# Performance work log

Hardware: AMD Instinct MI355X
Metric: run time of the kernel (lower is better)

## Reference

```python
"""Hybrid bidirectional encoder layer (Hymba-style parallel head groups), one shared weight set applied to two request groups.

Per layer (sandwich RMSNorm + adaLN shift/scale/gate from a per-sequence conditioning vector c):
  x <- x + 1/2 * gate1 * RMSNorm_post(SwiGLU_1(mod(RMSNorm_pre(x))))
  x <- x + gate2 * RMSNorm_post(W_out [PoolMixer(z_pool) | BiRWKV7(z_rwkv)]),  z = mod(RMSNorm_pre(x)) @ W_in
  x <- x + 1/2 * gate3 * RMSNorm_post(SwiGLU_2(mod(RMSNorm_pre(x))))
Inputs: x_prompt (BATCH, SEQ, D_MODEL), x_sample (DEC_BATCH, DEC_SEQ, D_MODEL),
        c_prompt (BATCH, D_MODEL), c_sample (DEC_BATCH, D_MODEL), weights with leading DEPTH axis.
Outputs: (y_prompt (BATCH, SEQ, D_MODEL), y_sample (DEC_BATCH, DEC_SEQ, D_MODEL)).
"""
import jax, jax.numpy as jnp
from jax import lax

D_MODEL = 1024
BATCH = 8
SEQ = 4096
DEPTH = 1
DEC_BATCH = 8
DEC_SEQ = 8192

D_POOL = D_MODEL // 2
D_RWKV = D_MODEL - D_POOL
POOL_WINDOWS = (2, 4, 8, 16)
N_POOL_GROUPS = len(POOL_WINDOWS)
POOL_GROUP = D_POOL // N_POOL_GROUPS
HEAD_DIM = 64
N_HEADS = D_RWKV // HEAD_DIM
R_DECAY = 64
R_AAA = 64
R_GATE = 160
N_DIR = 2
D_FF = 2816
P_RWKV = 3 * D_RWKV + N_DIR * R_DECAY + N_DIR * R_AAA + R_GATE
P_IN = D_POOL + P_RWKV
N_MOD = 9
RMS_EPS = 1e-6
GN_EPS = 64e-5
L2_EPS = 1e-12


def rmsnorm(x, g):
    x32 = x.astype(jnp.float32)
    y = x32 * lax.rsqrt(jnp.mean(x32 * x32, axis=-1, keepdims=True) + RMS_EPS) * g.astype(jnp.float32)
    return y.astype(x.dtype)


def modulate(h, shift, scale):
    return h * (1 + scale) + shift


def swiglu(h, w1, w3, w2):
    return (jax.nn.silu(h @ w1) * (h @ w3)) @ w2


def token_shift(z, mu):
    prev = jnp.pad(z[:, :-1], ((0, 0), (1, 0), (0, 0)))
    nxt = jnp.pad(z[:, 1:], ((0, 0), (0, 1), (0, 0)))
    return z + (0.5 * (prev + nxt) - z) * mu


def pool_mixer(z, pool_w, pool_scale):
    B, T, _ = z.shape
    z = z.astype(jnp.float32)
    cs = jnp.concatenate([jnp.zeros((B, 1, D_POOL), jnp.float32), jnp.cumsum(z, axis=1)], axis=1)
    t = jnp.arange(T)
    outs = []
    for gi, win in enumerate(POOL_WINDOWS):
        sl = slice(gi * POOL_GROUP, (gi + 1) * POOL_GROUP)
        lo = jnp.clip(t - win // 2, 0, T)
        hi = jnp.clip(t + win // 2, 0, T)
        csg = cs[..., sl]
        wsum = jnp.take(csg, hi, axis=1) - jnp.take(csg, lo, axis=1)
        count = (hi - lo).astype(jnp.float32)[None, :, None]
        outs.append(wsum / count - z[..., sl])
    p = jnp.stack(outs, axis=2)
    p = jnp.einsum('btgc,gcd->btgd', p, pool_w.astype(jnp.float32))
    return p.reshape(B, T, D_POOL) * pool_scale.astype(jnp.float32)


def wkv_scan(r, decay, k, v, kk, a, reverse):
    B, T, H, N = r.shape
    xs = tuple(jnp.moveaxis(t_, 1, 0) for t_ in (r, decay, k, v, -kk, kk * a))

    def step(S, inp):
        r_t, w_t, k_t, v_t, na_t, b_t = inp
        sa = jnp.einsum('bhvk,bhk->bhv', S, na_t)
        S = S * w_t[:, :, None, :] + sa[..., None] * b_t[:, :, None, :] + v_t[..., None] * k_t[:, :, None, :]
        y = jnp.einsum('bhvk,bhk->bhv', S, r_t)
        return S, y

    S0 = jnp.zeros((B, H, N, N), jnp.float32)
    _, y = lax.scan(step, S0, xs, reverse=reverse)
    return jnp.moveaxis(y, 0, 1)


def rwkv7_mixer(z, w0, w2, a0, a2, g2, k_k, k_a, r_k, lnx_g, lnx_b):
    B, T, _ = z.shape
    f32 = jnp.float32
    z = z.astype(f32)
    hd = lambda t_: t_.reshape(t_.shape[:-1] + (N_HEADS, HEAD_DIM))
    r = hd(z[..., 0:D_RWKV])
    k = hd(z[..., D_RWKV:2 * D_RWKV])
    v = hd(z[..., 2 * D_RWKV:3 * D_RWKV])
    o = 3 * D_RWKV
    zw = (z[..., o:o + R_DECAY], z[..., o + R_DECAY:o + 2 * R_DECAY])
    o += 2 * R_DECAY
    za = (z[..., o:o + R_AAA], z[..., o + R_AAA:o + 2 * R_AAA])
    o += 2 * R_AAA
    zg = z[..., o:o + R_GATE]
    kkh = hd(k_k.astype(f32))
    kah = hd(k_a.astype(f32))
    rkh = hd(r_k.astype(f32))
    kk = k * kkh
    kk = kk / jnp.maximum(jnp.sqrt(jnp.sum(kk * kk, axis=-1, keepdims=True)), L2_EPS)
    ys = []
    bonus = []
    for d in range(N_DIR):
        w_log = -jax.nn.softplus(-(w0[d].astype(f32) + jnp.tanh(zw[d]) @ w2[d].astype(f32))) - 0.5
        decay = hd(jnp.exp(-jnp.exp(w_log)))
        a = hd(jax.nn.sigmoid(a0[d].astype(f32) + za[d] @ a2[d].astype(f32)))
        k_d = k * (1 + (a - 1) * kah)
        ys.append(wkv_scan(r, decay, k_d, v, kk, a, reverse=(d == 1)))
        bonus.append(jnp.sum(r * k_d * rkh, axis=-1, keepdims=True) * v)
    y = ys[0] + ys[1]
    mean = jnp.mean(y, axis=-1, keepdims=True)
    var = jnp.mean(jnp.square(y - mean), axis=-1, keepdims=True)
    y = (y - mean) * lax.rsqrt(var + GN_EPS) * hd(lnx_g.astype(f32)) + hd(lnx_b.astype(f32))
    g = jax.nn.sigmoid(zg) @ g2.astype(f32)
    return (y + bonus[0] + bonus[1]).reshape(B, T, D_RWKV) * g


def encoder_layer(x, c, ada_w, ada_b, n1_pre, n1_post, f1_w1, f1_w3, f1_w2,
                  nm_pre, nm_post, w_in, shift_mu, pool_w, pool_scale,
                  w0, w2, a0, a2, g2, k_k, k_a, r_k, lnx_g, lnx_b, w_out,
                  n2_pre, n2_post, f2_w1, f2_w3, f2_w2):
    B = x.shape[0]
    mod = (jax.nn.silu(c) @ ada_w + ada_b).reshape(B, N_MOD, D_MODEL)[:, :, None, :]
    h = modulate(rmsnorm(x, n1_pre), mod[:, 0], mod[:, 1])
    x = x + 0.5 * mod[:, 2] * rmsnorm(swiglu(h, f1_w1, f1_w3, f1_w2), n1_post)
    h = modulate(rmsnorm(x, nm_pre), mod[:, 3], mod[:, 4])
    z = h @ w_in
    zp = z[..., :D_POOL]
    zr = token_shift(z[..., D_POOL:], shift_mu)
    m = jnp.concatenate([pool_mixer(zp, pool_w, pool_scale),
                         rwkv7_mixer(zr, w0, w2, a0, a2, g2, k_k, k_a, r_k, lnx_g, lnx_b)], axis=-1)
    m = m.astype(x.dtype) @ w_out
    x = x + mod[:, 5] * rmsnorm(m, nm_post)
    h = modulate(rmsnorm(x, n2_pre), mod[:, 6], mod[:, 7])
    x = x + 0.5 * mod[:, 8] * rmsnorm(swiglu(h, f2_w1, f2_w3, f2_w2), n2_post)
    return x


def encoder_trunk(x, c, params):
    for i in range(DEPTH):
        x = encoder_layer(x, c, *[p[i] for p in params])
    return x


def setup_inputs(seed: int = 0) -> dict:
    key = jax.random.key(seed)
    ks = iter(jax.random.split(key, 48))
    f32 = jnp.float32
    nrm = lambda shape, scale: scale * jax.random.normal(next(ks), shape, f32)
    L, D, F = DEPTH, D_MODEL, D_FF
    return {
        "x_prompt": nrm((BATCH, SEQ, D), 1.0),
        "x_sample": nrm((DEC_BATCH, DEC_SEQ, D), 1.0),
        "c_prompt": nrm((BATCH, D), 1.0),
        "c_sample": nrm((DEC_BATCH, D), 1.0),
        "ada_w": nrm((L, D, N_MOD * D), 0.5 * D ** -0.5),
        "ada_b": nrm((L, N_MOD * D), 0.01),
        "n1_pre": 1.0 + nrm((L, D), 0.05),
        "n1_post": 1.0 + nrm((L, D), 0.05),
        "f1_w1": nrm((L, D, F), D ** -0.5),
        "f1_w3": nrm((L, D, F), D ** -0.5),
        "f1_w2": nrm((L, F, D), F ** -0.5),
        "nm_pre": 1.0 + nrm((L, D), 0.05),
        "nm_post": 1.0 + nrm((L, D), 0.05),
        "w_in": nrm((L, D, P_IN), D ** -0.5),
        "shift_mu": jax.random.uniform(next(ks), (L, P_RWKV), f32),
        "pool_w": nrm((L, N_POOL_GROUPS, POOL_GROUP, POOL_GROUP), POOL_GROUP ** -0.5),
        "pool_scale": 1.0 + nrm((L, D_POOL), 0.1),
        "w0": -1.0 + nrm((L, N_DIR, D_RWKV), 0.5),
        "w2": nrm((L, N_DIR, R_DECAY, D_RWKV), R_DECAY ** -0.5),
        "a0": nrm((L, N_DIR, D_RWKV), 0.5),
        "a2": nrm((L, N_DIR, R_AAA, D_RWKV), 0.5 * R_AAA ** -0.5),
        "g2": nrm((L, R_GATE, D_RWKV), R_GATE ** -0.5),
        "k_k": 0.85 + nrm((L, D_RWKV), 0.05),
        "k_a": 1.0 + nrm((L, D_RWKV), 0.05),
        "r_k": nrm((L, D_RWKV), 0.5),
        "lnx_g": 1.0 + nrm((L, D_RWKV), 0.05),
        "lnx_b": nrm((L, D_RWKV), 0.01),
        "w_out": nrm((L, D, D), D ** -0.5),
        "n2_pre": 1.0 + nrm((L, D), 0.05),
        "n2_post": 1.0 + nrm((L, D), 0.05),
        "f2_w1": nrm((L, D, F), D ** -0.5),
        "f2_w3": nrm((L, D, F), D ** -0.5),
        "f2_w2": nrm((L, F, D), F ** -0.5),
    }


def reference(x_prompt, x_sample, c_prompt, c_sample, ada_w, ada_b, n1_pre, n1_post, f1_w1, f1_w3, f1_w2,
              nm_pre, nm_post, w_in, shift_mu, pool_w, pool_scale,
              w0, w2, a0, a2, g2, k_k, k_a, r_k, lnx_g, lnx_b, w_out,
              n2_pre, n2_post, f2_w1, f2_w3, f2_w2):
    params = (ada_w, ada_b, n1_pre, n1_post, f1_w1, f1_w3, f1_w2,
              nm_pre, nm_post, w_in, shift_mu, pool_w, pool_scale,
              w0, w2, a0, a2, g2, k_k, k_a, r_k, lnx_g, lnx_b, w_out,
              n2_pre, n2_post, f2_w1, f2_w3, f2_w2)
    y_prompt = encoder_trunk(x_prompt, c_prompt, params)
    y_sample = encoder_trunk(x_sample, c_sample, params)
    return (y_prompt, y_sample)
```

## Files before the change

kernel.hip:

```cpp
#include <hip/hip_runtime.h>
#include <hip/hip_cooperative_groups.h>
#include <cstdio>
namespace cg = cooperative_groups;

#ifndef ONE_LAUNCH
#define ONE_LAUNCH 1
#endif

typedef unsigned short bf16_t;
typedef short bf16x8 __attribute__((ext_vector_type(8)));
typedef float f32x4 __attribute__((ext_vector_type(4)));
typedef float f32x2 __attribute__((ext_vector_type(2)));
typedef unsigned u32x2 __attribute__((ext_vector_type(2)));
#define LAS __attribute__((address_space(3)))

constexpr int D = 1024, FF = 2816, NTOK = 98304, NPROMPT = 32768, ZLD = 2560, PINW = 2464;
constexpr int NTHR = 512;
constexpr int SMEM_BYTES = 162320;

struct Params {
  const float *x_prompt, *x_sample, *c_prompt, *c_sample, *ada_w, *ada_b, *n1_pre, *n1_post, *f1_w1, *f1_w3, *f1_w2,
      *nm_pre, *nm_post, *w_in, *shift_mu, *pool_w, *pool_scale, *w0, *w2, *a0, *a2, *g2, *k_k, *k_a, *r_k, *lnx_g, *lnx_b,
      *w_out, *n2_pre, *n2_post, *f2_w1, *f2_w3, *f2_w2;
  float* out;
  char* ws;
};
#define PREF const __attribute__((address_space(4))) Params&
constexpr size_t al256(size_t b) { return (b + 255) & ~(size_t)255; }
constexpr size_t OFF_W13A = 0;
constexpr size_t OFF_W13B = OFF_W13A + al256((size_t)2 * FF * D * 2);
constexpr size_t OFF_W2A = OFF_W13B + al256((size_t)2 * FF * D * 2);
constexpr size_t OFF_W2B = OFF_W2A + al256((size_t)D * FF * 2);
constexpr size_t OFF_WINT = OFF_W2B + al256((size_t)D * FF * 2);
constexpr size_t OFF_WOUTT = OFF_WINT + al256((size_t)ZLD * D * 2);
constexpr size_t OFF_MOD = OFF_WOUTT + al256((size_t)D * D * 2);
constexpr size_t OFF_SBON = OFF_MOD + al256((size_t)16 * 9216 * 4);
constexpr size_t OFF_RH = OFF_SBON + al256((size_t)NTOK * 16 * 4);
constexpr size_t OFF_RY = OFF_RH + al256((size_t)NTOK * D * 2);
constexpr size_t OFF_RU = OFF_RY + al256((size_t)NTOK * D * 2);
constexpr size_t OFF_ALORA = OFF_RU + al256((size_t)NTOK * FF * 2);
constexpr size_t OFF_BAR = OFF_ALORA + al256((size_t)NTOK * 256 * 2);
constexpr size_t WS_NEED = OFF_BAR + 16384;
#define P_W13A ((bf16_t*)(p.ws + OFF_W13A))
#define P_W13B ((bf16_t*)(p.ws + OFF_W13B))
#define P_W2A ((bf16_t*)(p.ws + OFF_W2A))
#define P_W2B ((bf16_t*)(p.ws + OFF_W2B))
#define P_WINT ((bf16_t*)(p.ws + OFF_WINT))
#define P_WOUTT ((bf16_t*)(p.ws + OFF_WOUTT))
#define P_MOD ((float*)(p.ws + OFF_MOD))
#define P_SBON ((float*)(p.ws + OFF_SBON))
#define P_RH ((bf16_t*)(p.ws + OFF_RH))
#define P_RY ((bf16_t*)(p.ws + OFF_RY))
#define P_RU ((bf16_t*)(p.ws + OFF_RU))
#define P_ALORA ((bf16_t*)(p.ws + OFF_ALORA))

typedef __bf16 bf16x2_t __attribute__((ext_vector_type(2)));
__device__ __forceinline__ unsigned cvt_pk_bf16(float lo, float hi) {
  f32x2 v = {lo, hi};
  bf16x2_t b = __builtin_convertvector(v, bf16x2_t);
  return __builtin_bit_cast(unsigned, b);
}
__device__ __forceinline__ float bf_lo(unsigned u) { return __uint_as_float(u << 16); }
__device__ __forceinline__ float bf_hi(unsigned u) { return __uint_as_float(u & 0xffff0000u); }
__device__ __forceinline__ float bf2f(bf16_t b) { return __uint_as_float(((unsigned)b) << 16); }
__device__ __forceinline__ void unpack8(uint4 v, float* o) {
  o[0] = bf_lo(v.x); o[1] = bf_hi(v.x); o[2] = bf_lo(v.y); o[3] = bf_hi(v.y);
  o[4] = bf_lo(v.z); o[5] = bf_hi(v.z); o[6] = bf_lo(v.w); o[7] = bf_hi(v.w);
}
__device__ __forceinline__ uint4 pack8(const float* o) {
  uint4 v; v.x = cvt_pk_bf16(o[0], o[1]); v.y = cvt_pk_bf16(o[2], o[3]); v.z = cvt_pk_bf16(o[4], o[5]); v.w = cvt_pk_bf16(o[6], o[7]);
  return v;
}
__device__ __forceinline__ float sigmoidf_(float x) { return __builtin_amdgcn_rcpf(1.f + __expf(-x)); }
template <int CTRL> __device__ __forceinline__ float dpp_f(float x) {
  return __int_as_float(__builtin_amdgcn_update_dpp(0, __float_as_int(x), CTRL, 0xf, 0xf, false));
}
__device__ __forceinline__ float row16_sum(float x) {
  x += dpp_f<0x128>(x); x += dpp_f<0x124>(x); x += dpp_f<0x122>(x); x += dpp_f<0x121>(x);
  return x;
}
template <class T> __device__ __forceinline__ T sel(bool c, T a, T b) { return c ? a : b; }
__device__ __forceinline__ int opaque_tid_w(int wid) {
  int l;
  asm volatile("v_mbcnt_lo_u32_b32 %0, -1, 0\n\tv_mbcnt_hi_u32_b32 %0, -1, %0" : "=v"(l));
  return wid * 64 + l;
}
#define opaque_tid() opaque_tid_w(wid_u)
__device__ __forceinline__ float wave_sum(float v) {
  v = row16_sum(v);
  const float a = __int_as_float(__builtin_amdgcn_readlane(__float_as_int(v), 0)), b = __int_as_float(__builtin_amdgcn_readlane(__float_as_int(v), 16));
  const float c = __int_as_float(__builtin_amdgcn_readlane(__float_as_int(v), 32)), d = __int_as_float(__builtin_amdgcn_readlane(__float_as_int(v), 48));
  return (a + b) + (c + d);
}
__device__ __forceinline__ float quad_sum(float x) { x += dpp_f<0xB1>(x); x += dpp_f<0x4E>(x); return x; }
__device__ __forceinline__ int seq_start(int s) { return s < 8 ? s * 4096 : NPROMPT + (s - 8) * 8192; }
// ... 444 lines not shown
        for (int q = 0; q < 8; ++q) acc[i][q] += v[q];
      }
      if (r == HALF + i) {
#pragma unroll
        for (int q = 0; q < 8; ++q) zc[i][q] = v[q];
      }
    }
  }
#pragma unroll
  for (int i = 0; i < 4; ++i) {
    const int ti = tbase + i;
    const float ic = 1.f / (float)(min(ti + HALF, T) - max(ti - HALF, 0));
    float o[8];
#pragma unroll
    for (int q = 0; q < 8; ++q) o[q] = acc[i][q] * ic - zc[i][q];
    *(uint4*)(mo + (size_t)(row_base + i) * D + c0) = pack8(o);
  }
}
__device__ __forceinline__ void pool_tile(const bf16_t* __restrict__ z, bf16_t* __restrict__ mo, int tile, int tid) {
  const int row0 = tile * 32;
  int s, t0, T;
  row_seq(row0, s, t0, T);
  const int oc = tid >> 3, seg = tid & 7, c0 = oc * 8, grp = __builtin_amdgcn_readfirstlane(oc >> 4);
  const int rb = row0 + seg * 4, tb = t0 + seg * 4;
  if (grp == 0) pool_seg<1>(z, mo, rb, tb, T, c0);
  else if (grp == 1) pool_seg<2>(z, mo, rb, tb, T, c0);
  else if (grp == 2) pool_seg<4>(z, mo, rb, tb, T, c0);
  else pool_seg<8>(z, mo, rb, tb, T, c0);
}

struct Raw16 { uint4 c0, c1, p0, p1, n0, n1; };
__device__ __forceinline__ void load_raw16(Raw16& r, const bf16_t* __restrict__ z, int row, int t, int T, int col) {
  const bf16_t* pz = z + (unsigned)(row * ZLD + col);
  r.c0 = *(const uint4*)pz; r.c1 = *(const uint4*)(pz + 8);
  r.p0 = make_uint4(0, 0, 0, 0); r.p1 = r.p0; r.n0 = r.p0; r.n1 = r.p0;
  if (t > 0) { r.p0 = *(const uint4*)(pz - ZLD); r.p1 = *(const uint4*)(pz - ZLD + 8); }
  if (t < T - 1) { r.n0 = *(const uint4*)(pz + ZLD); r.n1 = *(const uint4*)(pz + ZLD + 8); }
}
__device__ __forceinline__ void shift16(const Raw16& r, const float* c1, const float* c2, float* o) {
  float c[16], pv[16], nx[16];
  unpack8(r.c0, c); unpack8(r.c1, c + 8); unpack8(r.p0, pv); unpack8(r.p1, pv + 8); unpack8(r.n0, nx); unpack8(r.n1, nx + 8);
#pragma unroll
  for (int q = 0; q < 16; ++q) o[q] = c[q] * c1[q] + (pv[q] + nx[q]) * c2[q];
}
__device__ __forceinline__ bf16x8 ldfrag(const bf16_t* base, int stride, int row0, int k0, int fr, int fq) {
  return *reinterpret_cast<const bf16x8*>(base + (row0 + fr) * stride + k0 + fq * 8);
}
__device__ __forceinline__ uint2 pack4(f32x4 v) { uint2 u; u.x = cvt_pk_bf16(v[0], v[1]); u.y = cvt_pk_bf16(v[2], v[3]); return u; }
#define MFMA16(a, b, c) __builtin_amdgcn_mfma_f32_16x16x32_bf16(a, b, c, 0, 0, 0)

constexpr int CS_NAB = 0, CS_NAK = 4096, CS_NBRT = 8192, CS_NKRT = 10752, CS_QT = 13312, CS_W = 15872, CS_Z = 20992, CS_GT = 26112,
              CS_RYT = 35328, CS_VN = 39936;
constexpr int CS_AT = 49152, CS_RT = CS_AT + 4608, CS_BT = CS_RT + 4608, CS_KT = CS_BT + 4608, CS_BB = 67584, CS_KB = CS_BB + 5120,
              CS_VT = CS_KB + 5120, CS_ATT = 82944, CS_PL = 92160, CS_SBF = 92416, CS_PRIV = 110848, CS_CST = 143616, CS_BL = 145920;

__device__ __forceinline__ void lds_barrier() {
  asm volatile("s_waitcnt lgkmcnt(0)" ::: "memory");
  __builtin_amdgcn_s_barrier();
  asm volatile("" ::: "memory");
}
template <int Q> __device__ __forceinline__ float quad_bcast(float x) { return dpp_f<Q * 0x55>(x); }

template <int S0> __device__ __forceinline__ void solve_steps(float (&x)[8], const float* nab, int seg) {
  if constexpr (S0 < 32) {
    const float xs = quad_bcast<(S0 >> 3)>(x[S0 & 7]);
    const f32x4 n0 = *(const f32x4*)(nab + S0 * 32 + seg * 8), n1 = *(const f32x4*)(nab + S0 * 32 + seg * 8 + 4);
    x[0] += xs * n0[0]; x[1] += xs * n0[1]; x[2] += xs * n0[2]; x[3] += xs * n0[3];
    x[4] += xs * n1[0]; x[5] += xs * n1[1]; x[6] += xs * n1[2]; x[7] += xs * n1[3];
    solve_steps<S0 + 1>(x, nab, seg);
  }
}

template <int S0> __device__ __forceinline__ void solve16(float (&x)[8], const float* nb) {
  if constexpr (S0 < 16) {
    const float xs = (S0 >> 3) ? dpp_f<0xF5>(x[S0 & 7]) : dpp_f<0xA0>(x[S0 & 7]);
    const f32x4 n0 = *(const f32x4*)(nb + S0 * 32), n1 = *(const f32x4*)(nb + S0 * 32 + 4);
    x[0] += xs * n0[0]; x[1] += xs * n0[1]; x[2] += xs * n0[2]; x[3] += xs * n0[3];
    x[4] += xs * n1[0]; x[5] += xs * n1[1]; x[6] += xs * n1[2]; x[7] += xs * n1[3];
    solve16<S0 + 1>(x, nb);
  }
}

__device__ __forceinline__ void scan_phase(PREF p, char* smem, const int wid_u) {
  float* stepbuf = (float*)smem;
  float* Nab = (float*)(smem + CS_NAB);
  bf16_t* NakT = (bf16_t*)(smem + CS_NAK);
  bf16_t* VNb = (bf16_t*)(smem + CS_VN);
  bf16_t* T11b = (bf16_t*)(smem + CS_VN + 5120);
  bf16_t* M1T = (bf16_t*)(smem + CS_VN + 5120 + 1280);
  bf16_t* NbrT = (bf16_t*)(smem + CS_NBRT);
  bf16_t* NkrT = (bf16_t*)(smem + CS_NKRT);
  bf16_t* TT = (bf16_t*)(smem + CS_QT);
  bf16_t* Wb = (bf16_t*)(smem + CS_W);
  bf16_t* Zb = (bf16_t*)(smem + CS_Z);
  bf16_t* GT = (bf16_t*)(smem + CS_GT);
  bf16_t* RyT = (bf16_t*)(smem + CS_RYT);
  bf16_t* At = (bf16_t*)(smem + CS_AT);
  bf16_t* Rt = (bf16_t*)(smem + CS_RT);
  bf16_t* Bt = (bf16_t*)(smem + CS_BT);
  bf16_t* Kt = (bf16_t*)(smem + CS_KT);
  bf16_t* Bb = (bf16_t*)(smem + CS_BB);
  bf16_t* Kb = (bf16_t*)(smem + CS_KB);
  bf16_t* VT = (bf16_t*)(smem + CS_VT);
  bf16_t* AtTb = (bf16_t*)(smem + CS_ATT);
  float* PLs = (float*)(smem + CS_PL);
  bf16_t* Sbf = (bf16_t*)(smem + CS_SBF);
  float* cst = (float*)(smem + CS_CST);
  const bf16_t* z = P_RU;
  const int tid = opaque_tid();
  const int wave = __builtin_amdgcn_readfirstlane(tid >> 6), lane = tid & 63, fr = lane & 15, fq = lane >> 4;
  const int item = blockIdx.x;
  if (item < 256) {
    const int s = item < 128 ? 8 + (item >> 4) : ((item - 128) >> 4);
    const int h = (item & 15) >> 1, d = item & 1;
    const int T = s < 8 ? 4096 : 8192, r0seq = seq_start(s), nch = T / 32;
    bf16_t* yout = P_RY + (size_t)d * NTOK * 512;
    {
      const int g = tid >> 6, k = tid & 63;
      const float muk = p.shift_mu[1024 - 512 + h * 64 + k], mur = p.shift_mu[512 - 512 + h * 64 + k], muv = p.shift_mu[1536 - 512 + h * 64 + k];
      float v;
      if (g == 0) v = 0.5f * muk;
      else if (g == 1) v = 0.5f * mur;
      else if (g == 2) v = 1.f - muk;
      else if (g == 3) v = 1.f - mur;
      else if (g == 4) v = 1.f - muv;
      else if (g == 5) v = p.k_k[h * 64 + k];
      else if (g == 6) v = p.k_a[h * 64 + k];
      else v = p.r_k[h * 64 + k];
      cst[g * 64 + k] = v;
      if (g == 0) cst[8 * 64 + k] = 0.5f * muv;
      for (int i = tid; i < 2 * 64 * 72 / 2; i += NTHR) ((unsigned*)Sbf)[i] = 0u;
    }
    const int role = wave >> 1, th = wave & 1;
    const int tl = lane >> 2, cq = lane & 3;
    float* tmpa = (float*)(smem + CS_PRIV + (wave & 3) * 8192 + 2560);
    uint4* Blds = (uint4*)(smem + CS_BL) + (role & 1) * 512;
    float bias[4] = {0.f, 0.f, 0.f, 0.f};
    if (role < 2) {
      const float* lsrc = sel(role != 0, p.a2, p.w2) + (size_t)d * 64 * 512 + h * 64;
      if (th == 0) {
#pragma unroll
        for (int nt = 0; nt < 4; ++nt)
#pragma unroll
          for (int ks = 0; ks < 2; ++ks) {
            float o[8];
#pragma unroll
            for (int q = 0; q < 8; ++q) o[q] = lsrc[(size_t)(ks * 32 + fq * 8 + q) * 512 + nt * 16 + fr];
            Blds[(nt * 2 + ks) * 64 + lane] = pack8(o);
          }
      }
#pragma unroll
      for (int nt = 0; nt < 4; ++nt) bias[nt] = sel(role != 0, p.a0, p.w0)[d * 512 + h * 64 + nt * 16 + fr];
    }
    const int colA = 512 + h * 64 + cq * 16;
    const int colB = (role == 1 ? 1024 : 1536) + h * 64 + cq * 16;
    const int alo = (role == 0 ? d * 64 : 128 + d * 64) + fq * 8;
    Raw16 ra, rb;
    {
      const int j = th * 16 + tl, t = d ? T - 1 - j : j, row = r0seq + t;
      if (role == 2) load_raw16(ra, z, row, t, T, colA);
      if (role == 1 || role == 2) load_raw16(rb, z, row, t, T, colB);
      if (role < 2) {
        const int j2 = th * 16 + fr, t2 = d ? T - 1 - j2 : j2;
        const bf16_t* ap = P_ALORA + (unsigned)((r0seq + t2) * 256 + alo);
        ra.c0 = *(const uint4*)ap; ra.c1 = *(const uint4*)(ap + 32);
      }
    }
    f32x4 Sa = {0.f, 0.f, 0.f, 0.f}, Sb = Sa;
    uint2 y_def = make_uint2(0u, 0u);
    float sb_def = 0.f;
    const int mt = wave >> 1, hn = wave & 1, nt0 = 2 * hn, nt1 = 2 * hn + 1;
    __syncthreads();

    for (int c = 0; c < nch; ++c) {
      if (role < 3) {
        const int j = th * 16 + tl;
        const int istep = c * 32 + j;
        const int t = d ? T - 1 - istep : istep;
        const int row = r0seq + t;
        float v16[16];
        if (role < 2) {
          f32x4 acc[4] = {};
#pragma unroll
          for (int ks = 0; ks < 2; ++ks) {
            const uint4 au = ks == 0 ? ra.c0 : ra.c1;
            const bf16x8 a = *reinterpret_cast<const bf16x8*>(&au);
#pragma unroll
            for (int nt = 0; nt < 4; ++nt) { const uint4 bu = Blds[(nt * 2 + ks) * 64 + lane]; acc[nt] = MFMA16(a, *reinterpret_cast<const bf16x8*>(&bu), acc[nt]); }
          }
          if (role == 0) {
#pragma unroll
            for (int nt = 0; nt < 4; ++nt)
#pragma unroll
              for (int jj = 0; jj < 4; ++jj) {
                const float sg = sigmoidf_(bias[nt] + acc[nt][jj]);
                stepbuf[0 * SV + (th * 16 + fq * 4 + jj) * 64 + nt * 16 + fr] = __expf(-0.6065306597126334f * sg);
              }
            __builtin_amdgcn_wave_barrier();
            {
              float wl[16];
#pragma unroll
              for (int i = 0; i < 16; ++i) wl[i] = stepbuf[0 * SV + (th * 16 + i) * 64 + lane];
              float pr = 1.f;
#pragma unroll
              for (int i = 0; i < 16; ++i) { pr *= wl[i]; stepbuf[0 * SV + (th * 16 + i) * 64 + lane] = pr; }
            }
          } else {
#pragma unroll
            for (int nt = 0; nt < 4; ++nt)
#pragma unroll
              for (int jj = 0; jj < 4; ++jj) tmpa[(fq * 4 + jj) * 68 + nt * 16 + fr] = sigmoidf_(bias[nt] + acc[nt][jj]);
            __builtin_amdgcn_wave_barrier();
            float av[16], kd[16];
#pragma unroll
            for (int q = 0; q < 4; ++q) { f32x4 a4 = *(const f32x4*)(tmpa + tl * 68 + cq * 16 + q * 4); av[q * 4] = a4[0]; av[q * 4 + 1] = a4[1]; av[q * 4 + 2] = a4[2]; av[q * 4 + 3] = a4[3]; }
            shift16(rb, cst + 2 * 64 + cq * 16, cst + 0 * 64 + cq * 16, v16);
            float kk[16], ss = 0.f;
#pragma unroll
            for (int q = 0; q < 16; ++q) { kk[q] = v16[q] * cst[5 * 64 + cq * 16 + q]; ss += kk[q] * kk[q]; }
            ss = quad_sum(ss);
            const float inv = 1.f / fmaxf(sqrtf(ss), 1e-12f);
#pragma unroll
            for (int q = 0; q < 16; ++q) { kk[q] *= inv; kd[q] = v16[q] * (1.f + (av[q] - 1.f) * cst[6 * 64 + cq * 16 + q]); }
#pragma unroll
            for (int q = 0; q < 4; ++q) {
              *(f32x4*)(stepbuf + 3 * SV + j * 64 + cq * 16 + q * 4) = (f32x4){-kk[q * 4], -kk[q * 4 + 1], -kk[q * 4 + 2], -kk[q * 4 + 3]};
              *(f32x4*)(stepbuf + 4 * SV + j * 64 + cq * 16 + q * 4) = (f32x4){kk[q * 4] * av[q * 4], kk[q * 4 + 1] * av[q * 4 + 1], kk[q * 4 + 2] * av[q * 4 + 2], kk[q * 4 + 3] * av[q * 4 + 3]};
              *(f32x4*)(stepbuf + 1 * SV + j * 64 + cq * 16 + q * 4) = (f32x4){kd[q * 4], kd[q * 4 + 1], kd[q * 4 + 2], kd[q * 4 + 3]};
            }
          }
        } else {
          shift16(ra, cst + 3 * 64 + cq * 16, cst + 1 * 64 + cq * 16, v16);
#pragma unroll
          for (int q = 0; q < 4; ++q) *(f32x4*)(stepbuf + 2 * SV + j * 64 + cq * 16 + q * 4) = (f32x4){v16[q * 4], v16[q * 4 + 1], v16[q * 4 + 2], v16[q * 4 + 3]};
          shift16(rb, cst + 4 * 64 + cq * 16, cst + 8 * 64 + cq * 16, v16);
#pragma unroll
          for (int q = 0; q < 4; ++q) *(f32x4*)(stepbuf + 5 * SV + j * 64 + cq * 16 + q * 4) = (f32x4){v16[q * 4], v16[q * 4 + 1], v16[q * 4 + 2], v16[q * 4 + 3]};
        }
      }
      if (c > 0) {
        const int ip = (c - 1) * 32 + hn * 16 + fr, tp = d ? T - 1 - ip : ip;
        *(uint2*)(yout + (size_t)(r0seq + tp) * 512 + h * 64 + mt * 16 + fq * 4) = y_def;
        if (role == 2 && cq == 0) { const int is_ = (c - 1) * 32 + th * 16 + tl, tg = d ? T - 1 - is_ : is_; P_SBON[((size_t)(r0seq + tg) * 8 + h) * 2 + d] = sb_def; }
      }
      if (role < 3 && c + 1 < nch) {
        const int is2 = (c + 1) * 32 + th * 16 + tl;
        const int t2 = d ? T - 1 - is2 : is2;
        const int row2 = r0seq + t2;
        if (role == 2) load_raw16(ra, z, row2, t2, T, colA);
        if (role >= 1) load_raw16(rb, z, row2, t2, T, colB);
        if (role < 2) {
          const int is3 = (c + 1) * 32 + th * 16 + fr, t3 = d ? T - 1 - is3 : is3;
          const bf16_t* ap = P_ALORA + (unsigned)((r0seq + t3) * 256 + alo);
          ra.c0 = *(const uint4*)ap; ra.c1 = *(const uint4*)(ap + 32);
        }
      }
      lds_barrier();
      {
        const int k = lane, seg = wave;
        const float* sw = stepbuf + 0 * SV + k;
        const float P15 = sw[15 * 64];
        const float hiF = seg >= 4 ? P15 : 1.f;
        float P[5];
        P[0] = seg == 0 ? 1.f : sw[(4 * seg - 1) * 64] * (seg > 4 ? P15 : 1.f);
#pragma unroll
        for (int i = 0; i < 4; ++i) P[i + 1] = sw[(4 * seg + i) * 64] * hiF;
        const float PL = sw[31 * 64] * P15;
        if (role == 2) {
          const int j = th * 16 + tl;
          float bs = 0.f;
#pragma unroll
          for (int q = 0; q < 16; ++q) bs += stepbuf[2 * SV + j * 64 + cq * 16 + q] * stepbuf[1 * SV + j * 64 + cq * 16 + q] * cst[7 * 64 + cq * 16 + q];
          bs = quad_sum(bs);
          sb_def = bs;
        }
        f32x4 bb, kb, at, vv;
#pragma unroll
        for (int i = 0; i < 4; ++i) {
          const int t = 4 * seg + i;
          const float inv = __builtin_amdgcn_rcpf(P[i + 1]);
          const float a_ = P[i] * stepbuf[3 * SV + t * 64 + k];
          const float rraw = stepbuf[2 * SV + t * 64 + k], kraw = stepbuf[1 * SV + t * 64 + k];
          const float r_ = P[i + 1] * rraw;
          const float b_ = stepbuf[4 * SV + t * 64 + k] * inv;
          const float k_ = kraw * inv;

          At[t * 72 + k] = (bf16_t)(cvt_pk_bf16(a_, 0.f) & 0xffff);
          Rt[t * 72 + k] = (bf16_t)(cvt_pk_bf16(r_, 0.f) & 0xffff);
          Bt[t * 72 + k] = (bf16_t)(cvt_pk_bf16(b_, 0.f) & 0xffff);
          Kt[t * 72 + k] = (bf16_t)(cvt_pk_bf16(k_, 0.f) & 0xffff);
          bb[i] = b_ * PL; kb[i] = k_ * PL; at[i] = a_;
          vv[i] = stepbuf[5 * SV + t * 64 + k];
        }
        *(uint2*)(Bb + k * 40 + 4 * seg) = pack4(bb);
        *(uint2*)(Kb + k * 40 + 4 * seg) = pack4(kb);
        *(uint2*)(VT + k * 40 + 4 * seg) = pack4(vv);
        *(uint2*)(AtTb + k * 40 + 4 * seg) = pack4(at);
        if (seg == 0) PLs[k] = PL;
      }
      lds_barrier();
      {
        const int mat = wave >> 1, mts = wave & 1;
        const bf16_t* As = (mat & 1) ? Kt : Bt;
        const bf16_t* Bs = (mat & 2) ? Rt : At;
        f32x4 acc[2] = {};
#pragma unroll
        for (int ks = 0; ks < 2; ++ks) {
          const bf16x8 a = ldfrag(As, 72, mts * 16, ks * 32, fr, fq);
#pragma unroll
          for (int nt = 0; nt < 2; ++nt) acc[nt] = MFMA16(a, ldfrag(Bs, 72, nt * 16, ks * 32, fr, fq), acc[nt]);
        }
#pragma unroll
        for (int nt = 0; nt < 2; ++nt) {
          const int tcol = nt * 16 + fr;
          f32x4 v = acc[nt];
#pragma unroll
          for (int jj = 0; jj < 4; ++jj) {
            const int srow = mts * 16 + fq * 4 + jj;
            const bool keep = (mat & 2) ? (srow <= tcol) : (srow < tcol);
            v[jj] = keep ? v[jj] : 0.f;
          }
          if (mat == 0) {
#pragma unroll
            for (int jj = 0; jj < 4; ++jj) Nab[(mts * 16 + fq * 4 + jj) * 32 + tcol] = v[jj];
          } else {
            bf16_t* dst = mat == 1 ? NakT : mat == 2 ? NbrT : NkrT;
            *(uint2*)(dst + tcol * 40 + mts * 16 + fq * 4) = pack4(v);
          }
        }
      }
      lds_barrier();
      if (wave == 0) {
        const int irow = lane >> 1, hb = lane & 1, blk = lane >> 5, il = irow & 15;
        float x[8];
#pragma unroll
        for (int i = 0; i < 8; ++i) x[i] = (hb * 8 + i == il) ? 1.f : 0.f;
        const float* nb = Nab + (blk * 16) * 32 + blk * 16 + hb * 8;
        solve16<0>(x, nb);
#pragma unroll
        for (int i = 0; i < 8; ++i) TT[(blk * 16 + hb * 8 + i) * 40 + blk * 16 + il] = (bf16_t)(cvt_pk_bf16(x[i], 0.f) & 0xffff);
        if (blk == 0) *(uint4*)(T11b + il * 40 + hb * 8) = pack8(x);
        __builtin_amdgcn_wave_barrier();
        const f32x4 zero = {0.f, 0.f, 0.f, 0.f};
        bf16x8 zf;
#pragma unroll
        for (int i = 0; i < 8; ++i) zf[i] = 0;
        bf16x8 n12 = zf, t22 = zf, t11 = zf;
        if (fq < 2) {
          float o[8];
          const f32x4 n0 = *(const f32x4*)(Nab + fr * 32 + 16 + fq * 8), n1 = *(const f32x4*)(Nab + fr * 32 + 16 + fq * 8 + 4);
          o[0] = n0[0]; o[1] = n0[1]; o[2] = n0[2]; o[3] = n0[3]; o[4] = n1[0]; o[5] = n1[1]; o[6] = n1[2]; o[7] = n1[3];
          uint4 u = pack8(o);
          n12 = *reinterpret_cast<bf16x8*>(&u);
          t22 = *reinterpret_cast<const bf16x8*>(TT + (16 + fr) * 40 + 16 + fq * 8);
          t11 = *reinterpret_cast<const bf16x8*>(T11b + fr * 40 + fq * 8);
        }
        const f32x4 m1 = MFMA16(n12, t22, zero);
        *(uint2*)(M1T + fr * 40 + fq * 4) = pack4(m1);
        __builtin_amdgcn_wave_barrier();
        bf16x8 m1f = zf;
        if (fq < 2) m1f = *reinterpret_cast<const bf16x8*>(M1T + fr * 40 + fq * 8);
        const f32x4 t12 = MFMA16(t11, m1f, zero);
        *(uint2*)(TT + (16 + fr) * 40 + fq * 4) = pack4(t12);
      } else if (wave == 1) {
        unsigned z0;
        asm volatile("v_mov_b32 %0, 0" : "=v"(z0));
        *(uint2*)(TT + (lane >> 2) * 40 + 16 + (lane & 3) * 4) = make_uint2(z0, z0);
      } else if (wave < 6) {
        const int vtile = wave - 2;
        const bf16x8 vf = ldfrag(VT, 40, vtile * 16, 0, fr, fq);
        const f32x4 zero = {0.f, 0.f, 0.f, 0.f};
#pragma unroll
        for (int tt = 0; tt < 2; ++tt) {
          const f32x4 acc = MFMA16(ldfrag(NakT, 40, tt * 16, 0, fr, fq), vf, zero);
          *(uint2*)(VNb + (vtile * 16 + fr) * 40 + tt * 16 + fq * 4) = pack4(acc);
        }
      }
      lds_barrier();
      {
        const int tt = wave & 1, rt = wave >> 1;
        const f32x4 zero = {0.f, 0.f, 0.f, 0.f};
        const bf16x8 tf = ldfrag(TT, 40, tt * 16, 0, fr, fq);
        const f32x4 zacc = MFMA16(tf, ldfrag(VNb, 40, rt * 16, 0, fr, fq), zero);
        const f32x4 wacc = MFMA16(tf, ldfrag(AtTb, 40, rt * 16, 0, fr, fq), zero);
        *(uint2*)(Zb + (rt * 16 + fr) * 40 + tt * 16 + fq * 4) = pack4(zacc);
        *(uint2*)(Wb + (rt * 16 + fr) * 40 + tt * 16 + fq * 4) = pack4(wacc);
      }
      lds_barrier();
      f32x4 yacc = {0.f, 0.f, 0.f, 0.f};
      {
        const float pl0 = PLs[nt0 * 16 + fr], pl1 = PLs[nt1 * 16 + fr];
        Sa = Sa * pl0; Sb = Sb * pl1;
        const bf16x8 zf = ldfrag(Zb, 40, mt * 16, 0, fr, fq), vf = ldfrag(VT, 40, mt * 16, 0, fr, fq), wf = ldfrag(Wb, 40, mt * 16, 0, fr, fq);
        const bf16x8 bb0 = ldfrag(Bb, 40, nt0 * 16, 0, fr, fq), bb1 = ldfrag(Bb, 40, nt1 * 16, 0, fr, fq);
        const bf16x8 kb0 = ldfrag(Kb, 40, nt0 * 16, 0, fr, fq), kb1 = ldfrag(Kb, 40, nt1 * 16, 0, fr, fq);
        const bf16x8 nbr = ldfrag(NbrT, 40, hn * 16, 0, fr, fq), nkr = ldfrag(NkrT, 40, hn * 16, 0, fr, fq);
        Sa = MFMA16(zf, bb0, Sa); Sa = MFMA16(vf, kb0, Sa);
        Sb = MFMA16(zf, bb1, Sb); Sb = MFMA16(vf, kb1, Sb);
        yacc = MFMA16(zf, nbr, yacc); yacc = MFMA16(vf, nkr, yacc);
        const f32x4 zero = {0.f, 0.f, 0.f, 0.f};
        const f32x4 g0 = MFMA16(wf, bb0, zero), g1 = MFMA16(wf, bb1, zero);
        f32x4 ry = MFMA16(wf, nbr, zero);
        *(uint2*)(GT + (nt0 * 16 + fr) * 72 + mt * 16 + fq * 4) = pack4(g0);
        *(uint2*)(GT + (nt1 * 16 + fr) * 72 + mt * 16 + fq * 4) = pack4(g1);
        const uint2 rr = *(const uint2*)(Rt + (hn * 16 + fr) * 72 + mt * 16 + fq * 4);
        ry[0] += bf_lo(rr.x); ry[1] += bf_hi(rr.x); ry[2] += bf_lo(rr.y); ry[3] += bf_hi(rr.y);
        *(uint2*)(RyT + (hn * 16 + fr) * 72 + mt * 16 + fq * 4) = pack4(ry);
      }
      lds_barrier();
      {
        const bf16_t* Scur = Sbf + (c & 1) * 64 * 72;
        bf16_t* Snext = Sbf + ((c + 1) & 1) * 64 * 72;
#pragma unroll
        for (int ks = 0; ks < 2; ++ks) {
          const bf16x8 af = ldfrag(Scur, 72, mt * 16, ks * 32, fr, fq);
          Sa = MFMA16(af, ldfrag(GT, 72, nt0 * 16, ks * 32, fr, fq), Sa);
          Sb = MFMA16(af, ldfrag(GT, 72, nt1 * 16, ks * 32, fr, fq), Sb);
          yacc = MFMA16(af, ldfrag(RyT, 72, hn * 16, ks * 32, fr, fq), yacc);
        }
        y_def = pack4(yacc);
#pragma unroll
        for (int jj = 0; jj < 4; ++jj) {
          Snext[(mt * 16 + fq * 4 + jj) * 72 + nt0 * 16 + fr] = (bf16_t)(cvt_pk_bf16(Sa[jj], 0.f) & 0xffff);
          Snext[(mt * 16 + fq * 4 + jj) * 72 + nt1 * 16 + fr] = (bf16_t)(cvt_pk_bf16(Sb[jj], 0.f) & 0xffff);
        }
      }
      lds_barrier();
    }
    {
      const int ip = (nch - 1) * 32 + hn * 16 + fr, tp = d ? T - 1 - ip : ip;
      *(uint2*)(yout + (size_t)(r0seq + tp) * 512 + h * 64 + mt * 16 + fq * 4) = y_def;
      if (role == 2 && cq == 0) { const int is_ = (nch - 1) * 32 + th * 16 + tl, tg = d ? T - 1 - is_ : is_; P_SBON[((size_t)(r0seq + tg) * 8 + h) * 2 + d] = sb_def; }
    }
  }
  if (item >= 128) {
    const int nb = gridDim.x - 128;
    for (int tile = item - 128; tile < NTOK / 32; tile += nb) pool_tile(z, P_RH, tile, tid);
  }
}

__device__ __forceinline__ void post_phase(PREF p, char* smem, const int wid_u) {
  bf16_t* Ag = (bf16_t*)smem;
  bf16_t* vt = (bf16_t*)(smem + 12800);
  float* ys = (float*)(smem + 12800 + 33280);
  const bf16_t* z = P_RU;
  const bf16_t* yf = P_RY;
  const bf16_t* ybk = P_RY + (size_t)NTOK * 512;
  bf16_t* mo = P_RH;
  const int tid = opaque_tid(), w = tid >> 6, lane = tid & 63, fr = lane & 15, fq = lane >> 4;
  bf16x8 Bg[4][6];
#pragma unroll
  for (int nt = 0; nt < 4; ++nt)
#pragma unroll
    for (int ks = 0; ks < 6; ++ks) {
      float o[8];
#pragma unroll
      for (int q = 0; q < 8; ++q) { const int k = ks * 32 + fq * 8 + q; o[q] = k < 160 ? p.g2[(size_t)k * 512 + w * 64 + nt * 16 + fr] : 0.f; }
      uint4 u = pack8(o);
      Bg[nt][ks] = *reinterpret_cast<bf16x8*>(&u);
    }
  float lng[4], lnb[4];
#pragma unroll
  for (int nt = 0; nt < 4; ++nt) { lng[nt] = p.lnx_g[w * 64 + nt * 16 + fr]; lnb[nt] = p.lnx_b[w * 64 + nt * 16 + fr]; }

  for (int tile = blockIdx.x; tile < NTOK / 32; tile += gridDim.x) {
    const int row0 = tile * 32;
    int s, t0, T;
    row_seq(row0, s, t0, T);
    for (int idx = tid; idx < 32 * 24; idx += NTHR) {
      const int tok = idx / 24, oc = idx % 24;
      float o[8];
      if (oc < 20) {
        load_shift8(z, row0 + tok, t0 + tok, T, 2304 + oc * 8, p.shift_mu, o);
#pragma unroll
        for (int q = 0; q < 8; ++q) o[q] = sigmoidf_(o[q]);
      } else {
#pragma unroll
        for (int q = 0; q < 8; ++q) o[q] = 0.f;
      }
      *(uint4*)(Ag + tok * 200 + oc * 8) = pack8(o);
    }
#pragma unroll 1
    for (int half_ = 0; half_ < 2; ++half_) {
      uint4 zc[2], zp[2], zn[2], ya[2], yb4[2];
#pragma unroll
// ... 198 lines not shown
```

Baseline: 5.948 ms.

## Software-pipeline RWKV scan step prep into chunk loop and rebalance wave roles

Restructures the BiRWKV7 chunked scan so that per-step input preparation (LoRA MFMAs, token shift, key normalisation) for chunk c+1 is computed inside iteration c, overlapping it with the triangular solve and state update. Prefetch is pushed two chunks ahead. Roles are redistributed so four wave roles share the prep work, and some derived quantities (kd, b) are recomputed later from stored values. The LoRA B-fragments move from LDS into a global workspace table, which frees LDS for a relocated step buffer but adds global/cache loads in the inner loop. Solve work moves to waves 4/5 and sched_barriers are added in the solve.

Result: faster. 5.829 ms (-2.0%).

```diff
diff --git a/kernel.hip b/kernel.hip
--- a/kernel.hip
+++ b/kernel.hip
@@ -40,7 +40,8 @@
 constexpr size_t OFF_RU = OFF_RY + al256((size_t)NTOK * D * 2);
 constexpr size_t OFF_ALORA = OFF_RU + al256((size_t)NTOK * FF * 2);
 constexpr size_t OFF_BAR = OFF_ALORA + al256((size_t)NTOK * 256 * 2);
-constexpr size_t WS_NEED = OFF_BAR + 16384;
+constexpr size_t OFF_BTAB = OFF_BAR + 16384;
+constexpr size_t WS_NEED = OFF_BTAB + (size_t)256 * 16384;
 #define P_W13A ((bf16_t*)(p.ws + OFF_W13A))
 #define P_W13B ((bf16_t*)(p.ws + OFF_W13B))
 #define P_W2A ((bf16_t*)(p.ws + OFF_W2A))
@@ -591,7 +592,7 @@
 constexpr int CS_NAB = 0, CS_NAK = 4096, CS_NBRT = 8192, CS_NKRT = 10752, CS_QT = 13312, CS_W = 15872, CS_Z = 20992, CS_GT = 26112,
               CS_RYT = 35328, CS_VN = 39936;
 constexpr int CS_AT = 49152, CS_RT = CS_AT + 4608, CS_BT = CS_RT + 4608, CS_KT = CS_BT + 4608, CS_BB = 67584, CS_KB = CS_BB + 5120,
-              CS_VT = CS_KB + 5120, CS_ATT = 82944, CS_PL = 92160, CS_SBF = 92416, CS_PRIV = 110848, CS_CST = 143616, CS_BL = 145920;
+              CS_VT = CS_KB + 5120, CS_ATT = 82944, CS_PL = 92160, CS_SBF = 92416, CS_STEP = 110848, CS_CST = 160000;
 
 __device__ __forceinline__ void lds_barrier() {
   asm volatile("s_waitcnt lgkmcnt(0)" ::: "memory");
@@ -616,12 +617,13 @@
     const f32x4 n0 = *(const f32x4*)(nb + S0 * 32), n1 = *(const f32x4*)(nb + S0 * 32 + 4);
     x[0] += xs * n0[0]; x[1] += xs * n0[1]; x[2] += xs * n0[2]; x[3] += xs * n0[3];
     x[4] += xs * n1[0]; x[5] += xs * n1[1]; x[6] += xs * n1[2]; x[7] += xs * n1[3];
+    if constexpr ((S0 & 3) == 3) __builtin_amdgcn_sched_barrier(0);
     solve16<S0 + 1>(x, nb);
   }
 }
 
 __device__ __forceinline__ void scan_phase(PREF p, char* smem, const int wid_u) {
-  float* stepbuf = (float*)smem;
+  float* stepbuf = (float*)(smem + CS_STEP);
   float* Nab = (float*)(smem + CS_NAB);
   bf16_t* NakT = (bf16_t*)(smem + CS_NAK);
   bf16_t* VNb = (bf16_t*)(smem + CS_VN);
@@ -672,8 +674,8 @@
     }
     const int role = wave >> 1, th = wave & 1;
     const int tl = lane >> 2, cq = lane & 3;
-    float* tmpa = (float*)(smem + CS_PRIV + (wave & 3) * 8192 + 2560);
-    uint4* Blds = (uint4*)(smem + CS_BL) + (role & 1) * 512;
+    uint4* Btab0 = (uint4*)(p.ws + OFF_BTAB);
+    const unsigned bti = (unsigned)(item * 1024 + (role & 1) * 512 + lane);
     float bias[4] = {0.f, 0.f, 0.f, 0.f};
     if (role < 2) {
       const float* lsrc = sel(role != 0, p.a2, p.w2) + (size_t)d * 64 * 512 + h * 64;
@@ -685,20 +687,20 @@
             float o[8];
 #pragma unroll
             for (int q = 0; q < 8; ++q) o[q] = lsrc[(size_t)(ks * 32 + fq * 8 + q) * 512 + nt * 16 + fr];
-            Blds[(nt * 2 + ks) * 64 + lane] = pack8(o);
+            Btab0[bti + (unsigned)((nt * 2 + ks) * 64)] = pack8(o);
           }
       }
 #pragma unroll
       for (int nt = 0; nt < 4; ++nt) bias[nt] = sel(role != 0, p.a0, p.w0)[d * 512 + h * 64 + nt * 16 + fr];
     }
-    const int colA = 512 + h * 64 + cq * 16;
-    const int colB = (role == 1 ? 1024 : 1536) + h * 64 + cq * 16;
+    const int colA = (role == 2 ? 512 : 1024) + h * 64 + cq * 16;
+    const int colB = 1536 + h * 64 + cq * 16;
     const int alo = (role == 0 ? d * 64 : 128 + d * 64) + fq * 8;
     Raw16 ra, rb;
     {
       const int j = th * 16 + tl, t = d ? T - 1 - j : j, row = r0seq + t;
-      if (role == 2) load_raw16(ra, z, row, t, T, colA);
-      if (role == 1 || role == 2) load_raw16(rb, z, row, t, T, colB);
+      if (role >= 2) load_raw16(ra, z, row, t, T, colA);
+      if (role == 3) load_raw16(rb, z, row, t, T, colB);
       if (role < 2) {
         const int j2 = th * 16 + fr, t2 = d ? T - 1 - j2 : j2;
         const bf16_t* ap = P_ALORA + (unsigned)((r0seq + t2) * 256 + alo);
@@ -709,23 +711,23 @@
     uint2 y_def = make_uint2(0u, 0u);
     float sb_def = 0.f;
     const int mt = wave >> 1, hn = wave & 1, nt0 = 2 * hn, nt1 = 2 * hn + 1;
+    asm volatile("s_waitcnt vmcnt(0)" ::: "memory");
     __syncthreads();
 
-    for (int c = 0; c < nch; ++c) {
-      if (role < 3) {
+    {
+      {
         const int j = th * 16 + tl;
-        const int istep = c * 32 + j;
-        const int t = d ? T - 1 - istep : istep;
-        const int row = r0seq + t;
         float v16[16];
         if (role < 2) {
           f32x4 acc[4] = {};
+          unsigned bti_ = bti;
+          asm volatile("" : "+v"(bti_));
 #pragma unroll
           for (int ks = 0; ks < 2; ++ks) {
             const uint4 au = ks == 0 ? ra.c0 : ra.c1;
             const bf16x8 a = *reinterpret_cast<const bf16x8*>(&au);
 #pragma unroll
-            for (int nt = 0; nt < 4; ++nt) { const uint4 bu = Blds[(nt * 2 + ks) * 64 + lane]; acc[nt] = MFMA16(a, *reinterpret_cast<const bf16x8*>(&bu), acc[nt]); }
+            for (int nt = 0; nt < 4; ++nt) { const uint4 bu = Btab0[bti_ + (unsigned)((nt * 2 + ks) * 64)]; acc[nt] = MFMA16(a, *reinterpret_cast<const bf16x8*>(&bu), acc[nt]); }
           }
           if (role == 0) {
 #pragma unroll
@@ -748,53 +750,44 @@
 #pragma unroll
             for (int nt = 0; nt < 4; ++nt)
 #pragma unroll
-              for (int jj = 0; jj < 4; ++jj) tmpa[(fq * 4 + jj) * 68 + nt * 16 + fr] = sigmoidf_(bias[nt] + acc[nt][jj]);
-            __builtin_amdgcn_wave_barrier();
-            float av[16], kd[16];
-#pragma unroll
-            for (int q = 0; q < 4; ++q) { f32x4 a4 = *(const f32x4*)(tmpa + tl * 68 + cq * 16 + q * 4); av[q * 4] = a4[0]; av[q * 4 + 1] = a4[1]; av[q * 4 + 2] = a4[2]; av[q * 4 + 3] = a4[3]; }
-            shift16(rb, cst + 2 * 64 + cq * 16, cst + 0 * 64 + cq * 16, v16);
-            float kk[16], ss = 0.f;
-#pragma unroll
-            for (int q = 0; q < 16; ++q) { kk[q] = v16[q] * cst[5 * 64 + cq * 16 + q]; ss += kk[q] * kk[q]; }
-            ss = quad_sum(ss);
-            const float inv = 1.f / fmaxf(sqrtf(ss), 1e-12f);
-#pragma unroll
-            for (int q = 0; q < 16; ++q) { kk[q] *= inv; kd[q] = v16[q] * (1.f + (av[q] - 1.f) * cst[6 * 64 + cq * 16 + q]); }
-#pragma unroll
-            for (int q = 0; q < 4; ++q) {
-              *(f32x4*)(stepbuf + 3 * SV + j * 64 + cq * 16 + q * 4) = (f32x4){-kk[q * 4], -kk[q * 4 + 1], -kk[q * 4 + 2], -kk[q * 4 + 3]};
-              *(f32x4*)(stepbuf + 4 * SV + j * 64 + cq * 16 + q * 4) = (f32x4){kk[q * 4] * av[q * 4], kk[q * 4 + 1] * av[q * 4 + 1], kk[q * 4 + 2] * av[q * 4 + 2], kk[q * 4 + 3] * av[q * 4 + 3]};
-              *(f32x4*)(stepbuf + 1 * SV + j * 64 + cq * 16 + q * 4) = (f32x4){kd[q * 4], kd[q * 4 + 1], kd[q * 4 + 2], kd[q * 4 + 3]};
-            }
+              for (int jj = 0; jj < 4; ++jj) stepbuf[4 * SV + (th * 16 + fq * 4 + jj) * 64 + nt * 16 + fr] = sigmoidf_(bias[nt] + acc[nt][jj]);
           }
+        } else if (role == 2) {
+          shift16(ra, cst + 3 * 64 + cq * 16, cst + 1 * 64 + cq * 16, v16);
+#pragma unroll
+          for (int q = 0; q < 4; ++q) *(f32x4*)(stepbuf + 2 * SV + j * 64 + cq * 16 + q * 4) = (f32x4){v16[q * 4], v16[q * 4 + 1], v16[q * 4 + 2], v16[q * 4 + 3]};
         } else {
-          shift16(ra, cst + 3 * 64 + cq * 16, cst + 1 * 64 + cq * 16, v16);
-#pragma unroll
-          for (int q = 0; q < 4; ++q) *(f32x4*)(stepbuf + 2 * SV + j * 64 + cq * 16 + q * 4) = (f32x4){v16[q * 4], v16[q * 4 + 1], v16[q * 4 + 2], v16[q * 4 + 3]};
+          shift16(ra, cst + 2 * 64 + cq * 16, cst + 0 * 64 + cq * 16, v16);
+          float kk[16], ss = 0.f;
+#pragma unroll
+          for (int q = 0; q < 16; ++q) { kk[q] = v16[q] * cst[5 * 64 + cq * 16 + q]; ss += kk[q] * kk[q]; }
+          ss = quad_sum(ss);
+          const float inv = 1.f / fmaxf(sqrtf(ss), 1e-12f);
+#pragma unroll
+          for (int q = 0; q < 4; ++q) {
+            *(f32x4*)(stepbuf + 1 * SV + j * 64 + cq * 16 + q * 4) = (f32x4){v16[q * 4], v16[q * 4 + 1], v16[q * 4 + 2], v16[q * 4 + 3]};
+            *(f32x4*)(stepbuf + 3 * SV + j * 64 + cq * 16 + q * 4) = (f32x4){-kk[q * 4] * inv, -kk[q * 4 + 1] * inv, -kk[q * 4 + 2] * inv, -kk[q * 4 + 3] * inv};
+          }
           shift16(rb, cst + 4 * 64 + cq * 16, cst + 8 * 64 + cq * 16, v16);
 #pragma unroll
           for (int q = 0; q < 4; ++q) *(f32x4*)(stepbuf + 5 * SV + j * 64 + cq * 16 + q * 4) = (f32x4){v16[q * 4], v16[q * 4 + 1], v16[q * 4 + 2], v16[q * 4 + 3]};
         }
       }
-      if (c > 0) {
-        const int ip = (c - 1) * 32 + hn * 16 + fr, tp = d ? T - 1 - ip : ip;
-        *(uint2*)(yout + (size_t)(r0seq + tp) * 512 + h * 64 + mt * 16 + fq * 4) = y_def;
-        if (role == 2 && cq == 0) { const int is_ = (c - 1) * 32 + th * 16 + tl, tg = d ? T - 1 - is_ : is_; P_SBON[((size_t)(r0seq + tg) * 8 + h) * 2 + d] = sb_def; }
-      }
-      if (role < 3 && c + 1 < nch) {
-        const int is2 = (c + 1) * 32 + th * 16 + tl;
+      if (1 < nch) {
+        const int is2 = 32 + th * 16 + tl;
         const int t2 = d ? T - 1 - is2 : is2;
         const int row2 = r0seq + t2;
-        if (role == 2) load_raw16(ra, z, row2, t2, T, colA);
-        if (role >= 1) load_raw16(rb, z, row2, t2, T, colB);
+        if (role >= 2) load_raw16(ra, z, row2, t2, T, colA);
+        if (role == 3) load_raw16(rb, z, row2, t2, T, colB);
         if (role < 2) {
-          const int is3 = (c + 1) * 32 + th * 16 + fr, t3 = d ? T - 1 - is3 : is3;
+          const int is3 = 32 + th * 16 + fr, t3 = d ? T - 1 - is3 : is3;
           const bf16_t* ap = P_ALORA + (unsigned)((r0seq + t3) * 256 + alo);
           ra.c0 = *(const uint4*)ap; ra.c1 = *(const uint4*)(ap + 32);
         }
       }
       lds_barrier();
+    }
+    for (int c = 0; c < nch; ++c) {
       {
         const int k = lane, seg = wave;
         const float* sw = stepbuf + 0 * SV + k;
@@ -809,7 +802,10 @@
           const int j = th * 16 + tl;
           float bs = 0.f;
 #pragma unroll
-          for (int q = 0; q < 16; ++q) bs += stepbuf[2 * SV + j * 64 + cq * 16 + q] * stepbuf[1 * SV + j * 64 + cq * 16 + q] * cst[7 * 64 + cq * 16 + q];
+          for (int q = 0; q < 16; ++q) {
+            const float kd_ = stepbuf[1 * SV + j * 64 + cq * 16 + q] * (1.f + (stepbuf[4 * SV + j * 64 + cq * 16 + q] - 1.f) * cst[6 * 64 + cq * 16 + q]);
+            bs += stepbuf[2 * SV + j * 64 + cq * 16 + q] * kd_ * cst[7 * 64 + cq * 16 + q];
+          }
           bs = quad_sum(bs);
           sb_def = bs;
         }
@@ -818,10 +814,12 @@
         for (int i = 0; i < 4; ++i) {
           const int t = 4 * seg + i;
           const float inv = __builtin_amdgcn_rcpf(P[i + 1]);
-          const float a_ = P[i] * stepbuf[3 * SV + t * 64 + k];
-          const float rraw = stepbuf[2 * SV + t * 64 + k], kraw = stepbuf[1 * SV + t * 64 + k];
+          const float nav = stepbuf[3 * SV + t * 64 + k], av = stepbuf[4 * SV + t * 64 + k];
+          const float a_ = P[i] * nav;
+          const float rraw = stepbuf[2 * SV + t * 64 + k];
+          const float kraw = stepbuf[1 * SV + t * 64 + k] * (1.f + (av - 1.f) * cst[6 * 64 + k]);
           const float r_ = P[i + 1] * rraw;
-          const float b_ = stepbuf[4 * SV + t * 64 + k] * inv;
+          const float b_ = -nav * av * inv;
           const float k_ = kraw * inv;
 
           At[t * 72 + k] = (bf16_t)(cvt_pk_bf16(a_, 0.f) & 0xffff);
@@ -869,7 +867,7 @@
         }
       }
       lds_barrier();
-      if (wave == 0) {
+      if (wave == 4) {
         const int irow = lane >> 1, hb = lane & 1, blk = lane >> 5, il = irow & 15;
         float x[8];
 #pragma unroll
@@ -901,18 +899,95 @@
         if (fq < 2) m1f = *reinterpret_cast<const bf16x8*>(M1T + fr * 40 + fq * 8);
         const f32x4 t12 = MFMA16(t11, m1f, zero);
         *(uint2*)(TT + (16 + fr) * 40 + fq * 4) = pack4(t12);
-      } else if (wave == 1) {
+      } else if (wave == 5) {
         unsigned z0;
         asm volatile("v_mov_b32 %0, 0" : "=v"(z0));
         *(uint2*)(TT + (lane >> 2) * 40 + 16 + (lane & 3) * 4) = make_uint2(z0, z0);
-      } else if (wave < 6) {
-        const int vtile = wave - 2;
+      } else if (wave == 2 || wave == 3 || wave >= 6) {
+        const int vtile = wave < 4 ? wave - 2 : wave - 4;
         const bf16x8 vf = ldfrag(VT, 40, vtile * 16, 0, fr, fq);
         const f32x4 zero = {0.f, 0.f, 0.f, 0.f};
 #pragma unroll
         for (int tt = 0; tt < 2; ++tt) {
           const f32x4 acc = MFMA16(ldfrag(NakT, 40, tt * 16, 0, fr, fq), vf, zero);
           *(uint2*)(VNb + (vtile * 16 + fr) * 40 + tt * 16 + fq * 4) = pack4(acc);
+        }
+      }
+      if (c + 1 < nch) {
+      {
+        const int j = th * 16 + tl;
+        float v16[16];
+        if (role < 2) {
+          f32x4 acc[4] = {};
+          unsigned bti_ = bti;
+          asm volatile("" : "+v"(bti_));
+#pragma unroll
+          for (int ks = 0; ks < 2; ++ks) {
+            const uint4 au = ks == 0 ? ra.c0 : ra.c1;
+            const bf16x8 a = *reinterpret_cast<const bf16x8*>(&au);
+#pragma unroll
+            for (int nt = 0; nt < 4; ++nt) { const uint4 bu = Btab0[bti_ + (unsigned)((nt * 2 + ks) * 64)]; acc[nt] = MFMA16(a, *reinterpret_cast<const bf16x8*>(&bu), acc[nt]); }
+          }
+          if (role == 0) {
+#pragma unroll
+            for (int nt = 0; nt < 4; ++nt)
+#pragma unroll
+              for (int jj = 0; jj < 4; ++jj) {
+                const float sg = sigmoidf_(bias[nt] + acc[nt][jj]);
+                stepbuf[0 * SV + (th * 16 + fq * 4 + jj) * 64 + nt * 16 + fr] = __expf(-0.6065306597126334f * sg);
+              }
+            __builtin_amdgcn_wave_barrier();
+            {
+              float wl[16];
+#pragma unroll
+              for (int i = 0; i < 16; ++i) wl[i] = stepbuf[0 * SV + (th * 16 + i) * 64 + lane];
+              float pr = 1.f;
+#pragma unroll
+              for (int i = 0; i < 16; ++i) { pr *= wl[i]; stepbuf[0 * SV + (th * 16 + i) * 64 + lane] = pr; }
+            }
+          } else {
+#pragma unroll
+            for (int nt = 0; nt < 4; ++nt)
+#pragma unroll
+              for (int jj = 0; jj < 4; ++jj) stepbuf[4 * SV + (th * 16 + fq * 4 + jj) * 64 + nt * 16 + fr] = sigmoidf_(bias[nt] + acc[nt][jj]);
+          }
+        } else if (role == 2) {
+          shift16(ra, cst + 3 * 64 + cq * 16, cst + 1 * 64 + cq * 16, v16);
+#pragma unroll
+          for (int q = 0; q < 4; ++q) *(f32x4*)(stepbuf + 2 * SV + j * 64 + cq * 16 + q * 4) = (f32x4){v16[q * 4], v16[q * 4 + 1], v16[q * 4 + 2], v16[q * 4 + 3]};
+        } else {
+          shift16(ra, cst + 2 * 64 + cq * 16, cst + 0 * 64 + cq * 16, v16);
+          float kk[16], ss = 0.f;
+#pragma unroll
+          for (int q = 0; q < 16; ++q) { kk[q] = v16[q] * cst[5 * 64 + cq * 16 + q]; ss += kk[q] * kk[q]; }
+          ss = quad_sum(ss);
+          const float inv = 1.f / fmaxf(sqrtf(ss), 1e-12f);
+#pragma unroll
+          for (int q = 0; q < 4; ++q) {
+            *(f32x4*)(stepbuf + 1 * SV + j * 64 + cq * 16 + q * 4) = (f32x4){v16[q * 4], v16[q * 4 + 1], v16[q * 4 + 2], v16[q * 4 + 3]};
+            *(f32x4*)(stepbuf + 3 * SV + j * 64 + cq * 16 + q * 4) = (f32x4){-kk[q * 4] * inv, -kk[q * 4 + 1] * inv, -kk[q * 4 + 2] * inv, -kk[q * 4 + 3] * inv};
+          }
+          shift16(rb, cst + 4 * 64 + cq * 16, cst + 8 * 64 + cq * 16, v16);
+#pragma unroll
+          for (int q = 0; q < 4; ++q) *(f32x4*)(stepbuf + 5 * SV + j * 64 + cq * 16 + q * 4) = (f32x4){v16[q * 4], v16[q * 4 + 1], v16[q * 4 + 2], v16[q * 4 + 3]};
+        }
+      }
+      }
+      if (c > 0) {
+        const int ip = (c - 1) * 32 + hn * 16 + fr, tp = d ? T - 1 - ip : ip;
+        *(uint2*)(yout + (size_t)(r0seq + tp) * 512 + h * 64 + mt * 16 + fq * 4) = y_def;
+      }
+      if (role == 2 && cq == 0) { const int is_ = c * 32 + th * 16 + tl, tg = d ? T - 1 - is_ : is_; P_SBON[((size_t)(r0seq + tg) * 8 + h) * 2 + d] = sb_def; }
+      if (c + 2 < nch) {
+        const int is2 = (c + 2) * 32 + th * 16 + tl;
+        const int t2 = d ? T - 1 - is2 : is2;
+        const int row2 = r0seq + t2;
+        if (role >= 2) load_raw16(ra, z, row2, t2, T, colA);
+        if (role == 3) load_raw16(rb, z, row2, t2, T, colB);
+        if (role < 2) {
+          const int is3 = (c + 2) * 32 + th * 16 + fr, t3 = d ? T - 1 - is3 : is3;
+          const bf16_t* ap = P_ALORA + (unsigned)((r0seq + t3) * 256 + alo);
+          ra.c0 = *(const uint4*)ap; ra.c1 = *(const uint4*)(ap + 32);
         }
       }
       lds_barrier();
@@ -969,7 +1044,6 @@
     {
       const int ip = (nch - 1) * 32 + hn * 16 + fr, tp = d ? T - 1 - ip : ip;
       *(uint2*)(yout + (size_t)(r0seq + tp) * 512 + h * 64 + mt * 16 + fq * 4) = y_def;
-      if (role == 2 && cq == 0) { const int is_ = (nch - 1) * 32 + th * 16 + tl, tg = d ? T - 1 - is_ : is_; P_SBON[((size_t)(r0seq + tg) * 8 + h) * 2 + d] = sb_def; }
     }
   }
   if (item >= 128) {
```
